# Optimization experiments

Measured on AMD Instinct MI355X. Metric: run time of the kernel, lower is better.

Reference implementation:

```python
"""Hybrid bidirectional encoder trunk (2 interleaved layers) applied to two request groups with shared weights.

Layer i uses token mixer (i mod 2): mixer 0 is a bidirectional RWKV-7 time mixer, mixer 1 is grouped 2-D Fourier (FNet) mixing followed by a linear map.
Every layer is followed by a gated MLP with a centred depthwise convolution (width 3) over positions.
Pre-RMSNorm before each sub-layer, plain residual adds, one final RMSNorm. 16 learned meta tokens are prepended and dropped from the outputs.

Inputs:  x_prompt (BATCH, SEQ, D_MODEL), x_sample (DEC_BATCH, DEC_SEQ, D_MODEL), plus weights.
Outputs: (y_prompt (BATCH, SEQ, D_MODEL), y_sample (DEC_BATCH, DEC_SEQ, D_MODEL)).
"""
import jax, jax.numpy as jnp
from jax import lax

D_MODEL = 1024
BATCH = 32
SEQ = 2048
DEPTH = 2
DEC_BATCH = 16
DEC_SEQ = 4096

N_META = 16
N_MIXERS = 2
N_RWKV = (DEPTH + 1) // 2
N_FNET = DEPTH // 2
HEAD_SIZE = 64
N_HEADS = D_MODEL // HEAD_SIZE
DECAY_LORA = 64
AAA_LORA = 64
GATE_LORA = 160
N_MU = 6
FNET_GROUPS = 8
FNET_GROUP_DIM = D_MODEL // FNET_GROUPS
D_FF = 2816
CONV_WIDTH = 3
RMS_EPS = 1e-6
GN_EPS = 64e-5


def rmsnorm(x, g):
    xf = x.astype(jnp.float32)
    y = xf * lax.rsqrt(jnp.mean(xf * xf, axis=-1, keepdims=True) + RMS_EPS)
    return (y * g.astype(jnp.float32)).astype(x.dtype)


def split_heads(z):
    return z.reshape(z.shape[:-1] + (N_HEADS, HEAD_SIZE))


def _wkv_step(S, inp):
    r, decay, k, v, avec, b = inp
    sa = jnp.einsum('bhij,bhj->bhi', S, avec)
    S = S * decay[..., None, :] + sa[..., :, None] * b[..., None, :] + v[..., :, None] * k[..., None, :]
    out = jnp.einsum('bhij,bhj->bhi', S, r)
    return S, out


def wkv_scan(r, decay, k, v, avec, b, reverse):
    B, T, H, N = r.shape
    xs = tuple(jnp.moveaxis(z, 1, 0) for z in (r, decay, k, v, avec, b))
    S0 = jnp.zeros((B, H, N, N), jnp.float32)
    _, out = lax.scan(_wkv_step, S0, xs, reverse=reverse)
    return jnp.moveaxis(out, 0, 1)


def rwkv7_time_mix(h, mu, w_rkv, w0, w1, w2, a0, a1, a2, g1, g2, k_k, k_a, r_k, gn_w, gn_b, w_o):
    B, T, D = h.shape
    f32 = jnp.float32
    hp = jnp.pad(h, ((0, 0), (1, 1), (0, 0)))
    xx = 0.5 * (hp[:, :-2] + hp[:, 2:]) - h
    xr, xw, xk, xv, xa, xg = [h + xx * mu[i] for i in range(N_MU)]
    r = xr @ w_rkv[0]
    k = xk @ w_rkv[1]
    v = xv @ w_rkv[2]
    g = jax.nn.sigmoid(xg @ g1) @ g2
    w_lin = w0[:, None, None, :] + jnp.einsum('zbtr,zrd->zbtd', jnp.tanh(jnp.einsum('btd,zdr->zbtr', xw, w1)), w2)
    w_log = -jax.nn.softplus(-w_lin.astype(f32)) - 0.5
    decay = jnp.exp(-jnp.exp(w_log))
    a = jax.nn.sigmoid((a0[:, None, None, :] + jnp.einsum('zbtr,zrd->zbtd', jnp.einsum('btd,zdr->zbtr', xa, a1), a2)).astype(f32))
    rf = split_heads(r.astype(f32))
    vf = split_heads(v.astype(f32))
    kf = k.astype(f32)
    kk = split_heads(kf * k_k.astype(f32))
    kk = kk / jnp.maximum(jnp.sqrt(jnp.sum(kk * kk, axis=-1, keepdims=True)), 1e-12)
    k_dir = split_heads(kf[None] * (1.0 + (a - 1.0) * k_a.astype(f32)))
    b_dir = kk[None] * split_heads(a)
    decay_h = split_heads(decay)
    o_fwd = wkv_scan(rf, decay_h[0], k_dir[0], vf, -kk, b_dir[0], reverse=False)
    o_bwd = wkv_scan(rf, decay_h[1], k_dir[1], vf, -kk, b_dir[1], reverse=True)
    o = o_fwd + o_bwd
    mean = jnp.mean(o, axis=-1, keepdims=True)
    var = jnp.mean(jnp.square(o - mean), axis=-1, keepdims=True)
    o = ((o - mean) * lax.rsqrt(var + GN_EPS)).reshape(B, T, D) * gn_w.astype(f32) + gn_b.astype(f32)
    bonus = jnp.sum(jnp.sum(rf[None] * k_dir * r_k.astype(f32), axis=-1, keepdims=True), axis=0)
    o = o + (bonus * vf).reshape(B, T, D)
    return (o.astype(h.dtype) * g) @ w_o


def fourier_mix(h, w_f):
    B, T, D = h.shape
    hg = h.astype(jnp.float32).reshape(B, T, FNET_GROUPS, FNET_GROUP_DIM)
    f = jnp.fft.fftn(hg, axes=(1, 3), norm='ortho').real
    return f.reshape(B, T, D).astype(h.dtype) @ w_f


def conv_glu_ffn(h, w_in, conv_w, conv_b, w_out):
    u = h @ w_in
    act_in, lin = u[..., :D_FF], u[..., D_FF:]
    p = jnp.pad(act_in, ((0, 0), (1, 1), (0, 0)))
    c = p[:, :-2] * conv_w[0] + p[:, 1:-1] * conv_w[1] + p[:, 2:] * conv_w[2] + conv_b
    return (jax.nn.silu(c) * lin) @ w_out


def trunk(x, meta_tokens, norm_mix, norm_ffn, norm_final,
          rwkv_mu, rwkv_w_rkv, rwkv_w0, rwkv_w1, rwkv_w2, rwkv_a0, rwkv_a1, rwkv_a2,
          rwkv_g1, rwkv_g2, rwkv_k_k, rwkv_k_a, rwkv_r_k, rwkv_gn_w, rwkv_gn_b, rwkv_w_o,
          fnet_w_o, ffn_w_in, ffn_conv_w, ffn_conv_b, ffn_w_out):
    B = x.shape[0]
    meta = jnp.broadcast_to(meta_tokens.astype(x.dtype)[None], (B, N_META, D_MODEL))
    h = jnp.concatenate([meta, x], axis=1)
    for i in range(DEPTH):
        hn = rmsnorm(h, norm_mix[i])
        j = i // N_MIXERS
        if i % N_MIXERS == 0:
            h = h + rwkv7_time_mix(hn, rwkv_mu[j], rwkv_w_rkv[j], rwkv_w0[j], rwkv_w1[j], rwkv_w2[j],
                                   rwkv_a0[j], rwkv_a1[j], rwkv_a2[j], rwkv_g1[j], rwkv_g2[j],
                                   rwkv_k_k[j], rwkv_k_a[j], rwkv_r_k[j], rwkv_gn_w[j], rwkv_gn_b[j], rwkv_w_o[j])
        else:
            h = h + fourier_mix(hn, fnet_w_o[j])
        h = h + conv_glu_ffn(rmsnorm(h, norm_ffn[i]), ffn_w_in[i], ffn_conv_w[i], ffn_conv_b[i], ffn_w_out[i])
    return rmsnorm(h, norm_final)[:, N_META:]


def setup_inputs(seed: int = 0) -> dict:
    key = jax.random.key(seed)
    ks = jax.random.split(key, 32)
    nrm = jax.random.normal
    D = D_MODEL
    return {
        'x_prompt': nrm(ks[0], (BATCH, SEQ, D), jnp.float32),
        'x_sample': nrm(ks[1], (DEC_BATCH, DEC_SEQ, D), jnp.float32),
        'meta_tokens': nrm(ks[2], (N_META, D), jnp.float32),
        'norm_mix': 1.0 + 0.02 * nrm(ks[3], (DEPTH, D), jnp.float32),
        'norm_ffn': 1.0 + 0.02 * nrm(ks[4], (DEPTH, D), jnp.float32),
        'norm_final': 1.0 + 0.02 * nrm(ks[5], (D,), jnp.float32),
        'rwkv_mu': jax.random.uniform(ks[6], (N_RWKV, N_MU, D), jnp.float32),
        'rwkv_w_rkv': nrm(ks[7], (N_RWKV, 3, D, D), jnp.float32) * D ** -0.5,
        'rwkv_w0': jax.random.uniform(ks[8], (N_RWKV, 2, D), jnp.float32, -5.0, 1.0),
        'rwkv_w1': nrm(ks[9], (N_RWKV, 2, D, DECAY_LORA), jnp.float32) * D ** -0.5,
        'rwkv_w2': nrm(ks[10], (N_RWKV, 2, DECAY_LORA, D), jnp.float32) * 0.1 * DECAY_LORA ** -0.5,
        'rwkv_a0': 0.5 * nrm(ks[11], (N_RWKV, 2, D), jnp.float32),
        'rwkv_a1': nrm(ks[12], (N_RWKV, 2, D, AAA_LORA), jnp.float32) * D ** -0.5,
        'rwkv_a2': nrm(ks[13], (N_RWKV, 2, AAA_LORA, D), jnp.float32) * 0.1 * AAA_LORA ** -0.5,
        'rwkv_g1': nrm(ks[14], (N_RWKV, D, GATE_LORA), jnp.float32) * D ** -0.5,
        'rwkv_g2': nrm(ks[15], (N_RWKV, GATE_LORA, D), jnp.float32) * GATE_LORA ** -0.5,
        'rwkv_k_k': 0.85 + 0.02 * nrm(ks[16], (N_RWKV, D), jnp.float32),
        'rwkv_k_a': 1.0 + 0.02 * nrm(ks[17], (N_RWKV, D), jnp.float32),
        'rwkv_r_k': 0.1 * nrm(ks[18], (N_RWKV, N_HEADS, HEAD_SIZE), jnp.float32),
        'rwkv_gn_w': 1.0 + 0.02 * nrm(ks[19], (N_RWKV, D), jnp.float32),
        'rwkv_gn_b': 0.02 * nrm(ks[20], (N_RWKV, D), jnp.float32),
        'rwkv_w_o': nrm(ks[21], (N_RWKV, D, D), jnp.float32) * D ** -0.5,
        'fnet_w_o': nrm(ks[22], (N_FNET, D, D), jnp.float32) * D ** -0.5,
        'ffn_w_in': nrm(ks[23], (DEPTH, D, 2 * D_FF), jnp.float32) * D ** -0.5,
        'ffn_conv_w': nrm(ks[24], (DEPTH, CONV_WIDTH, D_FF), jnp.float32) * CONV_WIDTH ** -0.5,
        'ffn_conv_b': 0.02 * nrm(ks[25], (DEPTH, D_FF), jnp.float32),
        'ffn_w_out': nrm(ks[26], (DEPTH, D_FF, D), jnp.float32) * D_FF ** -0.5,
    }


def reference(x_prompt, x_sample, meta_tokens, norm_mix, norm_ffn, norm_final,
              rwkv_mu, rwkv_w_rkv, rwkv_w0, rwkv_w1, rwkv_w2, rwkv_a0, rwkv_a1, rwkv_a2,
              rwkv_g1, rwkv_g2, rwkv_k_k, rwkv_k_a, rwkv_r_k, rwkv_gn_w, rwkv_gn_b, rwkv_w_o,
              fnet_w_o, ffn_w_in, ffn_conv_w, ffn_conv_b, ffn_w_out):
    y_prompt = trunk(x_prompt, meta_tokens, norm_mix, norm_ffn, norm_final,
                     rwkv_mu, rwkv_w_rkv, rwkv_w0, rwkv_w1, rwkv_w2, rwkv_a0, rwkv_a1, rwkv_a2,
                     rwkv_g1, rwkv_g2, rwkv_k_k, rwkv_k_a, rwkv_r_k, rwkv_gn_w, rwkv_gn_b, rwkv_w_o,
                     fnet_w_o, ffn_w_in, ffn_conv_w, ffn_conv_b, ffn_w_out)
    y_sample = trunk(x_sample, meta_tokens, norm_mix, norm_ffn, norm_final,
                     rwkv_mu, rwkv_w_rkv, rwkv_w0, rwkv_w1, rwkv_w2, rwkv_a0, rwkv_a1, rwkv_a2,
                     rwkv_g1, rwkv_g2, rwkv_k_k, rwkv_k_a, rwkv_r_k, rwkv_gn_w, rwkv_gn_b, rwkv_w_o,
                     fnet_w_o, ffn_w_in, ffn_conv_w, ffn_conv_b, ffn_w_out)
    return (y_prompt, y_sample)
```

## Files before the change

### kernel.hip

```cpp
#include <hip/hip_runtime.h>
#include <hip/hip_cooperative_groups.h>
#include <cstdio>
namespace cg = cooperative_groups;

#ifndef MK_PER_PHASE
#define MK_PER_PHASE 0
#endif

#define LAS __attribute__((address_space(3)))
typedef unsigned short bf16_t;
typedef short bf16x8 __attribute__((ext_vector_type(8)));
typedef float f32x4 __attribute__((ext_vector_type(4)));
typedef unsigned u32x4 __attribute__((ext_vector_type(4)));
typedef unsigned u32x2 __attribute__((ext_vector_type(2)));
typedef float f32x2 __attribute__((ext_vector_type(2)));
typedef const __attribute__((address_space(4))) unsigned* cptr;

constexpr int D = 1024, DFF = 2816, NMETA = 16;
constexpr int RP = 33024;
constexpr int MT = RP / 256;
constexpr size_t SLOT = (size_t)RP * D * 2;
constexpr int NSLOT = 13;
constexpr size_t O_WRKV = NSLOT * SLOT;
constexpr size_t O_G1 = O_WRKV + (size_t)3072 * 1024 * 2;
constexpr size_t O_W1 = O_G1 + (size_t)256 * 1024 * 2;
constexpr size_t O_A1 = O_W1 + (size_t)256 * 1024 * 2;
constexpr size_t O_L2 = O_A1 + (size_t)256 * 1024 * 2;
constexpr size_t O_G2 = O_L2 + (size_t)4096 * 256 * 2;
constexpr size_t O_WO = O_G2 + (size_t)1024 * 256 * 2;
constexpr size_t O_WF = O_WO + (size_t)1024 * 1024 * 2;
constexpr size_t O_WIN = O_WF + (size_t)1024 * 1024 * 2;
constexpr size_t O_WOUT = O_WIN + (size_t)2 * 5632 * 1024 * 2;
constexpr size_t O_CHD = O_WOUT + (size_t)2 * 1024 * 2816 * 2;
constexpr int TP_P = 2112, TP_S = 4160, MP_P = 2304, MP_S = 4352;
constexpr size_t O_DFTP = O_CHD + (size_t)2048 * 1024 * 2;
constexpr size_t O_DFTS = O_DFTP + (size_t)MP_P * 2 * TP_P * 2;
constexpr size_t O_SS = O_DFTS + (size_t)MP_S * 2 * TP_S * 2;
constexpr size_t O_RSTD = O_SS + (size_t)3 * 16 * RP * 4;
constexpr size_t O_BONUS = O_RSTD + (size_t)3 * RP * 4;
constexpr size_t O_BAR = O_BONUS + (size_t)RP * 16 * 4;
constexpr size_t WS_END = O_BAR + 16384;

struct Params { const float* in[27]; float* out; unsigned char* ws; };
struct Ctx { int g, T, nseq, R, Tp, tm; const float* x; float* y; };

__device__ __forceinline__ Ctx get_ctx(const Params& p, int g) {
    Ctx c; c.g = g;
    if (g < 2) { c.T = 2064; c.nseq = 16; c.Tp = TP_P; c.tm = 9; c.x = p.in[0] + (size_t)g * 16 * 2048 * 1024; c.y = p.out + (size_t)g * 16 * 2048 * 1024; }
    else { c.T = 4112; c.nseq = 8; c.Tp = TP_S; c.tm = 17; c.x = p.in[1] + (size_t)(g - 2) * 8 * 4096 * 1024; c.y = p.out + (size_t)32 * 2048 * 1024 + (size_t)(g - 2) * 8 * 4096 * 1024; }
    c.R = c.nseq * c.T; return c;
}
__device__ __forceinline__ int ltid() { int t = threadIdx.x; asm volatile("" : "+v"(t)); return t; }
__device__ __forceinline__ unsigned char* slot(const Params& p, int i) { return p.ws + (size_t)i * SLOT; }

__device__ __forceinline__ unsigned pk2(float lo, float hi) { unsigned r; asm volatile("v_cvt_pk_bf16_f32 %0, %1, %2" : "=v"(r) : "v"(lo), "v"(hi)); return r; }
__device__ __forceinline__ float bflo(unsigned u) { return __uint_as_float(u << 16); }
__device__ __forceinline__ float bfhi(unsigned u) { return __uint_as_float(u & 0xffff0000u); }
// ... 36 lines not shown

__device__ __forceinline__ bool next_unit(const GemmPh& P, const Params& p, const Ctx& cx, int i, Unit& u) {
    const long Lg = (long)i * P.G + P.c; if (Lg >= P.nunits) return false;
    const int L = (int)Lg; u.s = 0; u.job = 0;
    if (P.kind == K_L1) {
        const int pm = L / 15, jn = L % 15; int job, pn;
        if (jn < 12) { job = jn >> 2; pn = jn & 3; } else { job = 3 + (jn - 12); pn = 0; }
        const int aslot = job == 0 ? 1 : job == 1 ? 3 : job == 2 ? 4 : job == 3 ? 6 : job == 4 ? 2 : 5;
        u.A = (const char*)slot(p, aslot) + (size_t)pm * 256 * 2048;
        const size_t boff = job < 3 ? O_WRKV + ((size_t)job * 1024 + pn * 256) * 2048 : job == 3 ? O_G1 : job == 4 ? O_W1 : O_A1;
        u.B = (const char*)p.ws + boff; u.pm = pm; u.pn = pn; u.job = job;
    } else if (P.kind == K_L2) {
        const int pm = L / 20, jn = L % 20; const int job = jn < 16 ? 0 : 1, pn = jn < 16 ? jn : jn - 16;
        u.A = (const char*)slot(p, 10) + (job == 0 ? (size_t)RP * 512 : 0) + (size_t)pm * 256 * 512;
        u.B = (const char*)p.ws + (job == 0 ? O_L2 : O_G2) + (size_t)pn * 256 * 512; u.pm = pm; u.pn = pn; u.job = job;
    } else if (P.kind == K_RES) {
        const int pm = L >> 2, pn = L & 3;
        u.A = P.A + (size_t)pm * 256 * P.lda * 2; u.B = P.B + (size_t)pn * 256 * P.ldb * 2; u.pm = pm; u.pn = pn;
    } else if (P.kind == K_U) {
        const int pm = L / 22, pn = L % 22;
        u.A = P.A + (size_t)pm * 256 * 2048; u.B = P.B + (size_t)pn * 256 * 2048; u.pm = pm; u.pn = pn;
    } else if (P.kind == K_CH) {
        const int pn = L >> 3, pm = L & 7;
        u.A = P.A + (size_t)pm * 256 * 2048 + (pm & 3) * 512; u.B = P.B + (size_t)pn * 256 * 2048 + (pm & 3) * 512; u.pm = pm; u.pn = pn;
    } else {
        const int per = cx.tm * 4, s = L / per, rem = L % per, pm = rem >> 2, pn = rem & 3;
        u.A = P.A + (size_t)pm * 256 * P.lda * 2; u.B = P.B + ((size_t)s * 1024 + pn * 256) * P.ldb * 2; u.pm = pm; u.pn = pn; u.s = s;
    }
    return true;
}

__device__ __forceinline__ void st8(unsigned char* ptr, const f32x4 a, const f32x4 b) {
    u32x4 o; o[0] = pk2(a[0], a[1]); o[1] = pk2(a[2], a[3]); o[2] = pk2(b[0], b[1]); o[3] = pk2(b[2], b[3]); *(u32x4*)ptr = o;
}
__device__ __forceinline__ float decaymap(float w) {
    const float e = 0.6065306597f / (1.f + __expf(-w)); return __expf(-e) - 1.f;
}
__device__ __forceinline__ float act_apply(int act, float x) {
    if (act == 1) return 1.f / (1.f + __expf(-x));
    if (act == 2) return 1.f - 2.f / (__expf(2.f * x) + 1.f);
    if (act == 3) return decaymap(x);
    return x;
}

__device__ __forceinline__ float rstd16(const float* ss, int r) {
    float s = 0.f;
#pragma unroll
// ... 32 lines not shown
        unsigned char* H = P.O;
#pragma unroll
        for (int ai = 0; ai < 2; ++ai)
#pragma unroll
            for (int m = 0; m < 4; ++m) { if ((m & 1) == 0) __builtin_amdgcn_sched_barrier(0); const int r = rbase + ai * 128 + m * 16; float sq = 0.f;
#pragma unroll
                for (int bj = 0; bj < 2; ++bj) { unsigned char* ptr = H + ((size_t)r * 1024 + cbase + bj * 128) * 2;
                    const u32x4 old = *(const u32x4*)ptr; u32x4 o; const f32x4 a0 = acc[ai][bj][m][0], a1 = acc[ai][bj][m][1];
                    o[0] = pk2(bflo(old[0]) + a0[0], bfhi(old[0]) + a0[1]); o[1] = pk2(bflo(old[1]) + a0[2], bfhi(old[1]) + a0[3]);
                    o[2] = pk2(bflo(old[2]) + a1[0], bfhi(old[2]) + a1[1]); o[3] = pk2(bflo(old[3]) + a1[2], bfhi(old[3]) + a1[3]);
#pragma unroll
                    for (int i = 0; i < 4; ++i) { const float rl = bflo(o[i]), rh = bfhi(o[i]); sq += rl * rl + rh * rh; }
                    *(u32x4*)ptr = o; }
                if (P.ss) { sq += __shfl_xor(sq, 16); sq += __shfl_xor(sq, 32); if (fq == 0) P.ss[(size_t)(u.pn * 4 + wc) * RP + r] = sq; } }
    } else if (P.kind == K_U) {
#pragma unroll
        for (int ai = 0; ai < 2; ++ai)
#pragma unroll
            for (int m = 0; m < 4; ++m) { if ((m & 1) == 0) __builtin_amdgcn_sched_barrier(0); const int r = rbase + ai * 128 + m * 16; const float rs = P.ssin[r];
#pragma unroll
                for (int bj = 0; bj < 2; ++bj) st8(P.O + ((size_t)r * 5632 + cbase + bj * 128) * 2, acc[ai][bj][m][0] * rs, acc[ai][bj][m][1] * rs); }
    } else if (P.kind == K_CH) {
#pragma unroll
        for (int bj = 0; bj < 2; ++bj) { const int n0 = cbase + bj * 128; const bool ok = n0 < cx.R; const int nn = ok ? n0 : 0;
            const int s = nn / cx.T, t = nn - s * cx.T; f32x4 r0, r1;
#pragma unroll
            for (int i = 0; i < 4; ++i) { r0[i] = P.ssin[nn + i]; r1[i] = P.ssin[nn + 4 + i]; }
#pragma unroll
            for (int ai = 0; ai < 2; ++ai)
#pragma unroll
                for (int m = 0; m < 4; ++m) { if ((m & 1) == 0) __builtin_amdgcn_sched_barrier(0); const int rr = rbase + ai * 128 + m * 16; const int cs = rr >> 10, ch = rr & 1023;
                    if (ok) st8(P.O + ((((size_t)s * 1024 + ch) * 2 + cs) * cx.Tp + t) * 2, acc[ai][bj][m][0] * r0, acc[ai][bj][m][1] * r1); } }
    } else {
#pragma unroll
        for (int ai = 0; ai < 2; ++ai)
#pragma unroll
            for (int m = 0; m < 4; ++m) { if ((m & 1) == 0) __builtin_amdgcn_sched_barrier(0); const int k = rbase + ai * 128 + m * 16; const size_t row = (size_t)u.s * cx.T + k;
#pragma unroll
                for (int bj = 0; bj < 2; ++bj) if (k < cx.T) st8(P.O + (row * 1024 + cbase + bj * 128) * 2, acc[ai][bj][m][0], acc[ai][bj][m][1]); }
    }
}

template <int KIND> __device__ __forceinline__ void gemm_phase(LAS unsigned char* lds, GemmPh P, const Params& p, const Ctx& cx) {
    P.kind = KIND;
    const int tid = ltid(), wid = __builtin_amdgcn_readfirstlane(tid >> 6), lane = tid & 63, wr = wid >> 2, wc = wid & 3, fr = lane & 15, fq = lane >> 4;
    const int nt = P.K / BK;
    unsigned voffA[2], voffB[2];
#pragma unroll
    for (int i = 0; i < 2; ++i) { int R, C; stage_rc(tid * 16 + i * 8192, R, C); const int Rb = (R & ~31) + perm32(R & 31);
        voffA[i] = (unsigned)(R * P.lda + C) * 2u; voffB[i] = (unsigned)(Rb * P.ldb + C) * 2u; }
    const size_t kstep = (size_t)(BK * 2);
    const size_t hstepA = (size_t)HALF * P.lda * 2, hstepB = (size_t)HALF * P.ldb * 2;
    const unsigned ldsw = (unsigned)wid * 1024u;
    const int aoff = lds_byte(wr * 64 + fr, fq * 8), boff = lds_byte(wc * 32 + fr, fq * 8);
#define PG8_SA(b, h) (((b) * 2 + (h)) * HTB)
// ... 114 lines not shown
    tr_job(tile, p.in[22], D, D, ws + O_WF, 1024, 0, 1024, 1024, nullptr, cnt, b, G);
    for (int l = 0; l < 2; ++l) {
        tr_job(tile, p.in[23] + (size_t)l * D * 5632, D, 5632, ws + O_WIN + (size_t)l * 5632 * 1024 * 2, 1024, 0, 1024, 5632, p.in[4] + l * D, cnt, b, G);
        tr_job(tile, p.in[26] + (size_t)l * DFF * D, DFF, D, ws + O_WOUT + (size_t)l * 1024 * DFF * 2, DFF, 0, DFF, 1024, nullptr, cnt, b, G);
    }
    const size_t gt = (size_t)blockIdx.x * 512 + ltid(), NT = (size_t)gridDim.x * 512;
    const float* nm1 = p.in[3] + D;
    for (size_t e = gt; e < (size_t)2048 * 128; e += NT) {
        const int rr = (int)(e >> 7), c0 = (int)(e & 127) * 8; const int cs = rr >> 10, ch = rr & 1023; float v[8];
#pragma unroll
        for (int i = 0; i < 8; ++i) { const int c = c0 + i; float val = 0.f;
            if ((c >> 7) == (ch >> 7)) { const int m = ((ch & 127) * (c & 127)) & 127; float sn, cn; sincospif((float)m * (1.f / 64.f), &sn, &cn); val = (cs ? sn : cn) * nm1[c] * 0.08838834764831845f; }
            v[i] = val; }
        u32x4 o; o[0] = pk2(v[0], v[1]); o[1] = pk2(v[2], v[3]); o[2] = pk2(v[4], v[5]); o[3] = pk2(v[6], v[7]);
        *(u32x4*)(ws + O_CHD + e * 16) = o;
    }
    for (int ty = 0; ty < 2; ++ty) {
        const int T = ty ? 4112 : 2064, Tp = ty ? TP_S : TP_P, Mp = ty ? MP_S : MP_P; const int rowv = 2 * Tp / 8;
        unsigned char* dst = ws + (ty ? O_DFTS : O_DFTP); const float isq = rsqrtf((float)T), invT = 2.f / (float)T;
        for (size_t e = gt; e < (size_t)Mp * rowv; e += NT) {
            const int k = (int)(e / rowv), kk0 = (int)(e % rowv) * 8; float v[8];
#pragma unroll
            for (int i = 0; i < 8; ++i) { const int kk = kk0 + i; const int issin = kk >= Tp, t = issin ? kk - Tp : kk; float val = 0.f;
                if (k < T && t < T) { const int m = (int)(((long)k * t) % T); float sn, cn; sincospif((float)m * invT, &sn, &cn); val = (issin ? -sn : cn) * isq; }
                v[i] = val; }
            u32x4 o; o[0] = pk2(v[0], v[1]); o[1] = pk2(v[2], v[3]); o[2] = pk2(v[4], v[5]); o[3] = pk2(v[6], v[7]);
            *(u32x4*)(dst + e * 16) = o;
        }
    }
}

__device__ __forceinline__ void ea_load_row(const Params& p, const Ctx& c, int s, int pos, int lane, float (&v)[16]) {
    if (pos < 0 || pos >= c.T) {
#pragma unroll
        for (int i = 0; i < 16; ++i) v[i] = 0.f;
        return; }
    const float* src = pos < NMETA ? p.in[2] + (size_t)pos * D : c.x + ((size_t)s * (c.T - NMETA) + (pos - NMETA)) * D;
#pragma unroll
    for (int j = 0; j < 4; ++j) { const f32x4 t = *(const f32x4*)(src + j * 256 + lane * 4); v[4 * j] = t[0]; v[4 * j + 1] = t[1]; v[4 * j + 2] = t[2]; v[4 * j + 3] = t[3]; }
}
__device__ __forceinline__ void ea_store_row(unsigned char* base, size_t row, int lane, const float (&v)[16]) {
#pragma unroll
    for (int j = 0; j < 4; ++j) { u32x2 o; o[0] = pk2(v[4 * j], v[4 * j + 1]); o[1] = pk2(v[4 * j + 2], v[4 * j + 3]); *(u32x2*)(base + (row * 1024 + j * 256 + lane * 4) * 2) = o; }
}
__device__ __forceinline__ void ea_norm(float (&v)[16], const float (&nw)[16]) {
    float ss = 0.f;
#pragma unroll
// ... 44 lines not shown
        float k[16], a0[16], a1[16], r[16];
        load16bf(slot(p, 8), e, k); load16bf(slot(p, 3), e, a0); load16bf(slot(p, 4), e, a1); load16bf(slot(p, 7), e, r);
        float kk[16], n2 = 0.f;
#pragma unroll
        for (int i = 0; i < 16; ++i) { kk[i] = k[i] * kkw[i]; n2 += kk[i] * kk[i]; }
        n2 += __shfl_xor(n2, 1); n2 += __shfl_xor(n2, 2);
        const float inv = 1.f / fmaxf(sqrtf(n2), 1e-12f);
        float kd0[16], kd1[16], bon = 0.f;
#pragma unroll
        for (int i = 0; i < 16; ++i) { kk[i] *= inv; kd0[i] = k[i] * (1.f + (a0[i] - 1.f) * kaw[i]); kd1[i] = k[i] * (1.f + (a1[i] - 1.f) * kaw[i]);
            bon += r[i] * (kd0[i] + kd1[i]) * rkw[i]; a0[i] *= kk[i]; a1[i] *= kk[i]; }
        bon += __shfl_xor(bon, 1); bon += __shfl_xor(bon, 2);
        if ((lane & 3) == 0) bonus[(size_t)row * 16 + (lane >> 2)] = bon;
        store16bf(slot(p, 8), e, kk); store16bf(slot(p, 3), e, a0); store16bf(slot(p, 4), e, a1);
        store16bf(slot(p, 6), e, kd0); store16bf(slot(p, 10), e, kd1);
    }
}

__device__ __forceinline__ float half_sum(float x) {
    const unsigned a = __float_as_uint(x); auto r = __builtin_amdgcn_permlane32_swap(a, a, false, false);
    return __uint_as_float(r[0]) + __uint_as_float(r[1]);
}
__device__ __forceinline__ float ldbf(const unsigned char* base, int idx) { return __uint_as_float(((unsigned)((const bf16_t*)base)[idx]) << 16); }
__device__ __forceinline__ void phase_scan(LAS unsigned char* lds, const Params& p, const Ctx& c) {
    const int tid = ltid(); const int wave = __builtin_amdgcn_readfirstlane(tid >> 6), lane = tid & 63;
    const int nitem = c.nseq * 64; const int r32 = lane & 31, jh = lane >> 5;
    LAS float* wb = (LAS float*)(lds + wave * 16384);
    LAS float* oring = wb + 1024;
    for (int w = blockIdx.x + gridDim.x * wave; w < nitem; w += gridDim.x * 8) {
        const int q = w >> 1, rh = w & 1; const int dir = q & 1, hh = (q >> 1) & 15, s = q >> 5;
        const size_t e0 = (size_t)s * c.T * 1024 + hh * 64;
        const unsigned char* Rb = slot(p, 7) + e0 * 2; const unsigned char* Kkb = slot(p, 8) + e0 * 2; const unsigned char* Vb = slot(p, 9) + e0 * 2;
        const unsigned char* Ngb = slot(p, 1 + dir) + e0 * 2; const unsigned char* Bdb = slot(p, 3 + dir) + e0 * 2;
        const unsigned char* Kdb = slot(p, dir ? 10 : 6) + e0 * 2; unsigned char* Ob = slot(p, 11 + dir) + e0 * 2;
        const int vrow = rh * 32 + r32;
        const int step = dir ? -2048 : 2048; long ro = dir ? (long)(c.T - 1) * 2048 : 0;
        f32x2 S2[16];
#pragma unroll
        for (int j = 0; j < 16; ++j) S2[j] = (f32x2){0.f, 0.f};
        float xr[8][6];
#define SCAN_LD(dst, tt) do { const int _t = (tt) < c.T ? (tt) : c.T - 1; const long _r = ro0 + (long)_t * step; \
            dst[0] = ldbf(Kkb + _r, lane); dst[1] = ldbf(Ngb + _r, lane); dst[2] = ldbf(Bdb + _r, lane); dst[3] = ldbf(Kdb + _r, lane); dst[4] = ldbf(Rb + _r, lane); dst[5] = ldbf(Vb + _r, vrow); } while (0)
#define SCAN_RD4(dst, base, jj) do { dst[0] = ((const LAS f32x4*)((base) + 64))[jj]; dst[1] = ((const LAS f32x4*)((base) + 128))[jj]; dst[2] = ((const LAS f32x4*)((base) + 192))[jj]; dst[3] = ((const LAS f32x4*)((base) + 256))[jj]; \
            dst[4] = ((const LAS f32x4*)((base) + 64))[(jj) + 1]; dst[5] = ((const LAS f32x4*)((base) + 128))[(jj) + 1]; dst[6] = ((const LAS f32x4*)((base) + 192))[(jj) + 1]; dst[7] = ((const LAS f32x4*)((base) + 256))[(jj) + 1]; } while (0)
#define SCAN_UPD(src, jj) do { _Pragma("unroll") for (int _h = 0; _h < 2; ++_h) { const f32x4 g4 = src[4 * _h], b4 = src[4 * _h + 1], d4 = src[4 * _h + 2], r4 = src[4 * _h + 3]; const int _j = 2 * ((jj) + _h); \
            f32x2 s0 = S2[_j], s1 = S2[_j + 1]; \
            s0 = __builtin_elementwise_fma(s0, (f32x2){g4[0], g4[1]}, s0); s1 = __builtin_elementwise_fma(s1, (f32x2){g4[2], g4[3]}, s1); \
            s0 = __builtin_elementwise_fma(sa2, (f32x2){b4[0], b4[1]}, s0); s1 = __builtin_elementwise_fma(sa2, (f32x2){b4[2], b4[3]}, s1); \
            s0 = __builtin_elementwise_fma(v2, (f32x2){d4[0], d4[1]}, s0); s1 = __builtin_elementwise_fma(v2, (f32x2){d4[2], d4[3]}, s1); \
            S2[_j] = s0; S2[_j + 1] = s1; \
            oa0 = __builtin_elementwise_fma(s0, (f32x2){r4[0], r4[1]}, oa0); oa1 = __builtin_elementwise_fma(s1, (f32x2){r4[2], r4[3]}, oa1); } } while (0)
        const long ro0 = ro;
        { float x[6]; SCAN_LD(x, 0); wb[lane] = x[0]; wb[64 + lane] = x[1]; wb[128 + lane] = x[2]; wb[192 + lane] = x[3]; wb[256 + lane] = x[4]; xr[0][5] = x[5]; }
        float vi = xr[0][5];
#pragma unroll
        for (int k = 1; k < 8; ++k) SCAN_LD(xr[k], k);
        SCAN_LD(xr[0], 8);
        f32x4 kq[8];
#pragma unroll
        for (int j = 0; j < 8; ++j) kq[j] = ((const LAS f32x4*)(wb + jh * 32))[j];
        int fstart = 0;
        for (int tb = 0; tb < c.T; tb += 8) {
#pragma unroll
            for (int k = 0; k < 8; ++k) {
                const int t = tb + k;
                const LAS float* sb = wb + (k & 1) * 512 + jh * 32; LAS float* sn = wb + ((k + 1) & 1) * 512;
                f32x4 P[8], Q[8];
                SCAN_RD4(P, sb, 0);
                __builtin_amdgcn_sched_barrier(0);
                f32x2 a0 = (f32x2){0.f, 0.f}, a1 = (f32x2){0.f, 0.f};
#pragma unroll
                for (int j = 0; j < 8; ++j) { a0 = __builtin_elementwise_fma(S2[2 * j], (f32x2){kq[j][0], kq[j][1]}, a0); a1 = __builtin_elementwise_fma(S2[2 * j + 1], (f32x2){kq[j][2], kq[j][3]}, a1); }
                float (&xs)[6] = xr[(k + 1) & 7];
                sn[lane] = xs[0]; sn[64 + lane] = xs[1]; sn[128 + lane] = xs[2]; sn[192 + lane] = xs[3]; sn[256 + lane] = xs[4];
                const float vcur = vi; vi = xs[5];
                SCAN_LD(xs, t + 9);
                const float sa = -half_sum((a0[0] + a0[1]) + (a1[0] + a1[1]));
                const f32x2 sa2 = (f32x2){sa, sa}, v2 = (f32x2){vcur, vcur};
                f32x2 oa0 = (f32x2){0.f, 0.f}, oa1 = (f32x2){0.f, 0.f};
                SCAN_RD4(Q, sb, 2);
                __builtin_amdgcn_sched_barrier(0);
                SCAN_UPD(P, 0);
                __builtin_amdgcn_sched_barrier(0);
                SCAN_RD4(P, sb, 4);
                __builtin_amdgcn_sched_barrier(0);
                SCAN_UPD(Q, 2);
                __builtin_amdgcn_sched_barrier(0);
                SCAN_RD4(Q, sb, 6);
                __builtin_amdgcn_sched_barrier(0);
                SCAN_UPD(P, 4);
                __builtin_amdgcn_sched_barrier(0);
#pragma unroll
                for (int j = 0; j < 8; ++j) kq[j] = ((const LAS f32x4*)(sn + jh * 32))[j];
                __builtin_amdgcn_sched_barrier(0);
                SCAN_UPD(Q, 6);
                const float ov = half_sum((oa0[0] + oa0[1]) + (oa1[0] + oa1[1]));
                if (jh == 0) oring[(t & 63) * 32 + r32] = ov;
            }
            const int tend = tb + 8, nfl = tend - fstart;
            if (nfl == 64 || tend >= c.T) {
                for (int idx = lane; idx < nfl * 32; idx += 64) { const int st = idx >> 5, row = idx & 31;
                    ((bf16_t*)(Ob + ro0 + (long)(fstart + st) * step))[rh * 32 + row] = (bf16_t)(pk2(oring[idx], 0.f) & 0xffffu); }
                fstart = tend;
            }
        }
#undef SCAN_LD
#undef SCAN_RD4
#undef SCAN_UPD
    }
}

__device__ __forceinline__ void phase_postscan(const Params& p, const Ctx& c) {
    const int wave = __builtin_amdgcn_readfirstlane(ltid() >> 6), lane = ltid() & 63;
    const int gw = blockIdx.x * 8 + wave, NW = gridDim.x * 8; const int ch0 = lane * 16;
    float gw_[16], gb_[16]; load16f(p.in[19] + ch0, gw_); load16f(p.in[20] + ch0, gb_);
    const float* bonus = (const float*)(p.ws + O_BONUS);
    for (int row = gw; row < c.R; row += NW) {
        const size_t e = (size_t)row * 1024 + ch0;
        float of[16], ob[16], v[16], g[16];
        load16bf(slot(p, 11), e, of); load16bf(slot(p, 12), e, ob); load16bf(slot(p, 9), e, v); load16bf(slot(p, 5), e, g);
        float sum = 0.f;
#pragma unroll
        for (int i = 0; i < 16; ++i) { of[i] += ob[i]; sum += of[i]; }
        sum += __shfl_xor(sum, 1); sum += __shfl_xor(sum, 2); const float mean = sum * (1.f / 64.f);
        float var = 0.f;
#pragma unroll
        for (int i = 0; i < 16; ++i) { of[i] -= mean; var += of[i] * of[i]; }
        var += __shfl_xor(var, 1); var += __shfl_xor(var, 2); const float rs = rsqrtf(var * (1.f / 64.f) + 64e-5f);
        const float bon = bonus[(size_t)row * 16 + (lane >> 2)];
#pragma unroll
        for (int i = 0; i < 16; ++i) of[i] = (of[i] * rs * gw_[i] + gb_[i] + bon * v[i]) * g[i];
        store16bf(slot(p, 1), e, of);
// ... 93 lines not shown
            const unsigned og = xb_add(&bar[XB_TOP], 1u);
            const unsigned tg = og / nx;
            if (og + 1u == (tg + 1u) * nx) xb_add(&bar[XB_TOPGEN], 1u);
            else XB_SPIN(xb_ld(&bar[XB_TOPGEN]) == tg, bar);
            __builtin_amdgcn_fence(__ATOMIC_ACQUIRE, "agent");
            xb_add(&bar[XB_XGEN(b.x)], 1u);
            asm volatile("s_waitcnt vmcnt(0)" ::: "memory");
        } else {
            XB_SPIN(xb_ld(&bar[XB_XGEN(b.x)]) == gen, bar);
            __builtin_amdgcn_fence(__ATOMIC_ACQUIRE, "agent");
            asm volatile("s_waitcnt vmcnt(0)" ::: "memory");
        }
    }
    __syncthreads();
}

constexpr int NSUB = 20, NPHASE = 1 + 4 * NSUB;

__device__ __forceinline__ void phase_rstd(const Params& p, int which) {
    const float* part = (const float*)(p.ws + O_SS) + (size_t)which * 16 * RP; float* rs = (float*)(p.ws + O_RSTD) + (size_t)which * RP;
    for (int r = blockIdx.x * 512 + ltid(); r < RP; r += gridDim.x * 512) rs[r] = rstd16(part, r);
}

__device__ __forceinline__ void run_phase(LAS unsigned char* lds, const Params& p, int ph) {
    if (ph == 0) { prep_phase(lds, p); return; }
    const int g = (ph - 1) / NSUB, sp = (ph - 1) % NSUB; const Ctx c = get_ctx(p, g);
    GemmPh P; P.G = gridDim.x; P.c = blockIdx.x; P.A = nullptr; P.B = nullptr; P.O = nullptr; P.ss = nullptr; P.ssin = nullptr; P.ldo = 0; P.kind = -1;
    float* ssb = (float*)(p.ws + O_SS); const float* rsb = (const float*)(p.ws + O_RSTD);
    switch (sp) {
    case 1: P.kind = K_L1; P.nunits = MT * 15; P.lda = 1024; P.ldb = 1024; P.K = 1024; break;
    case 2: P.kind = K_L2; P.nunits = MT * 20; P.lda = 256; P.ldb = 256; P.K = 256; break;
    case 6: P.kind = K_RES; P.nunits = MT * 4; P.lda = 1024; P.ldb = 1024; P.K = 1024; P.A = (const char*)slot(p, 1); P.B = (const char*)p.ws + O_WO; P.O = slot(p, 0); P.ss = ssb; break;
    case 8: case 16: { const int l = sp == 8 ? 0 : 1; P.kind = K_U; P.nunits = MT * 22; P.lda = 1024; P.ldb = 1024; P.K = 1024; P.A = (const char*)slot(p, 0); P.B = (const char*)p.ws + O_WIN + (size_t)l * 5632 * 1024 * 2;
        P.O = slot(p, 1); P.ssin = rsb + (l ? 2 * RP : 0); } break;
    case 10: case 18: { const int l = sp == 10 ? 0 : 1; P.kind = K_RES; P.nunits = MT * 4; P.lda = DFF; P.ldb = DFF; P.K = DFF; P.A = (const char*)slot(p, 7); P.B = (const char*)p.ws + O_WOUT + (size_t)l * 1024 * DFF * 2;
        P.O = slot(p, 0); P.ss = l ? nullptr : ssb + 16 * RP; } break;
    case 12: P.kind = K_CH; P.nunits = MT * 8; P.lda = 1024; P.ldb = 1024; P.K = 256; P.A = (const char*)p.ws + O_CHD; P.B = (const char*)slot(p, 0); P.O = slot(p, 1); P.ssin = rsb + RP; break;
    case 13: P.kind = K_TD; P.nunits = c.nseq * c.tm * 4; P.lda = 2 * c.Tp; P.ldb = 2 * c.Tp; P.K = 2 * c.Tp; P.A = (const char*)p.ws + (g < 2 ? O_DFTP : O_DFTS); P.B = (const char*)slot(p, 1); P.O = slot(p, 4); break;
    case 14: P.kind = K_RES; P.nunits = MT * 4; P.lda = 1024; P.ldb = 1024; P.K = 1024; P.A = (const char*)slot(p, 4); P.B = (const char*)p.ws + O_WF; P.O = slot(p, 0); P.ss = ssb + 2 * 16 * RP; break;
    default: break;
    }
    if (P.kind >= 0) {
        switch (P.kind) {
        case K_L1: gemm_phase<K_L1>(lds, P, p, c); break;
        case K_L2: gemm_phase<K_L2>(lds, P, p, c); break;
        case K_RES: gemm_phase<K_RES>(lds, P, p, c); break;
        case K_U: gemm_phase<K_U>(lds, P, p, c); break;
        case K_CH: gemm_phase<K_CH>(lds, P, p, c); break;
        default: gemm_phase<K_TD>(lds, P, p, c); break;
        }
        if (sp == 12) {
            const int padw = c.Tp - c.T; const size_t nrows = (size_t)c.nseq * 2048, n = nrows * padw; bf16_t* yT = (bf16_t*)slot(p, 1);
            for (size_t i = (size_t)blockIdx.x * 512 + ltid(); i < n; i += (size_t)gridDim.x * 512) { const size_t rr = i / padw; const int cc = (int)(i - rr * padw); yT[rr * c.Tp + c.T + cc] = 0; } }
        return;
    }
    if (sp == 0) phase_mix(p, c);
    else if (sp == 3) phase_prescan(p, c);
    else if (sp == 4) phase_scan(lds, p, c);
    else if (sp == 5) phase_postscan(p, c);
    else if (sp == 7 || sp == 11 || sp == 15) phase_rstd(p, sp == 7 ? 0 : sp == 11 ? 1 : 2);
    else if (sp == 9 || sp == 17) phase_glu(p, c, sp == 9 ? 0 : 1);
    else phase_final(p, c);
}

__global__ void __launch_bounds__(512, 2) mega(Params p, int ph_lo, int ph_hi) {
    extern __shared__ __attribute__((aligned(16))) unsigned char shm[];
    LAS unsigned char* lds = (LAS unsigned char*)shm;
    cg::grid_group grid = cg::this_grid();
    volatile LAS unsigned* st = (volatile LAS unsigned*)(lds + STAGE_BYTES);
    if (threadIdx.x == 0) { st[0] = 0u; st[1] = 0u; }
    __syncthreads();
    const XcdBarrier xb = xcd_barrier_post((unsigned*)(p.ws + O_BAR), st);
    for (int ph = ph_lo; ph < ph_hi; ++ph) {
        if (ph == ph_lo + 1) grid.sync();
        else if (ph > ph_lo) xcd_barrier(xb);
        run_phase(lds, p, ph);
    }
}

extern "C" void kernel_launch(void* const* d_in, const int* in_sizes, int n_in, void* d_out, int out_size, void* d_ws, size_t ws_size, hipStream_t stream) {
    static int grid = 0;
    if (grid == 0) {
        if (n_in != 27 || ws_size < WS_END) { fprintf(stderr, "kernel_launch: need 27 inputs and %zu B of workspace (got %d, %zu)\n", (size_t)WS_END, n_in, ws_size); grid = -1; return; }
// ... 23 lines not shown
```

Before: 20.79 ms.

## Fold real-input DFT symmetry into FNet mixing and parametrize WKV scan lane split

For the FNet token mixer, the RMS-normalised input is folded into even (x[t]+x[T-t]) and odd (x[t]-x[T-t]) halves before the channel DFT. That halves the padded time length (Tp) and the K dimension of the time DFT GEMM, and the DFT table keeps only the needed cosine and sine terms. The separate rstd pass and the pad-zeroing loop for that step are removed. The WKV scan is rewritten as a template with configurable rows-per-lane and lane-partition factor, so the long sample group uses a 4-way split of the state columns with permlane-based reductions, giving more parallel work items. The risks are an extra fold pass that reads each row twice, and correctness depending on how the folded halves map onto the DFT.

```diff
diff --git a/kernel.hip b/kernel.hip
--- a/kernel.hip
+++ b/kernel.hip
@@ -32,7 +32,7 @@
 constexpr size_t O_WIN = O_WF + (size_t)1024 * 1024 * 2;
 constexpr size_t O_WOUT = O_WIN + (size_t)2 * 5632 * 1024 * 2;
 constexpr size_t O_CHD = O_WOUT + (size_t)2 * 1024 * 2816 * 2;
-constexpr int TP_P = 2112, TP_S = 4160, MP_P = 2304, MP_S = 4352;
+constexpr int TP_P = 1088, TP_S = 2112, MP_P = 2304, MP_S = 4352;
 constexpr size_t O_DFTP = O_CHD + (size_t)2048 * 1024 * 2;
 constexpr size_t O_DFTS = O_DFTP + (size_t)MP_P * 2 * TP_P * 2;
 constexpr size_t O_SS = O_DFTS + (size_t)MP_S * 2 * TP_S * 2;
@@ -115,7 +115,7 @@
         u.A = P.A + (size_t)pm * 256 * 2048; u.B = P.B + (size_t)pn * 256 * 2048; u.pm = pm; u.pn = pn;
     } else if (P.kind == K_CH) {
         const int pn = L >> 3, pm = L & 7;
-        u.A = P.A + (size_t)pm * 256 * 2048 + (pm & 3) * 512; u.B = P.B + (size_t)pn * 256 * 2048 + (pm & 3) * 512; u.pm = pm; u.pn = pn;
+        u.A = P.A + (size_t)pm * 256 * 2048 + (pm & 3) * 512; u.B = (const char*)slot(p, pm < 4 ? 5 : 6) + (size_t)pn * 256 * 2048 + (pm & 3) * 512; u.pm = pm; u.pn = pn;
     } else {
         const int per = cx.tm * 4, s = L / per, rem = L % per, pm = rem >> 2, pn = rem & 3;
         u.A = P.A + (size_t)pm * 256 * P.lda * 2; u.B = P.B + ((size_t)s * 1024 + pn * 256) * P.ldb * 2; u.pm = pm; u.pn = pn; u.s = s;
@@ -194,15 +194,12 @@
                 for (int bj = 0; bj < 2; ++bj) st8(P.O + ((size_t)r * 5632 + cbase + bj * 128) * 2, acc[ai][bj][m][0] * rs, acc[ai][bj][m][1] * rs); }
     } else if (P.kind == K_CH) {
 #pragma unroll
-        for (int bj = 0; bj < 2; ++bj) { const int n0 = cbase + bj * 128; const bool ok = n0 < cx.R; const int nn = ok ? n0 : 0;
-            const int s = nn / cx.T, t = nn - s * cx.T; f32x4 r0, r1;
-#pragma unroll
-            for (int i = 0; i < 4; ++i) { r0[i] = P.ssin[nn + i]; r1[i] = P.ssin[nn + 4 + i]; }
+        for (int bj = 0; bj < 2; ++bj) { const int n0 = cbase + bj * 128; const int s = n0 / cx.Tp, t = n0 - s * cx.Tp;
 #pragma unroll
             for (int ai = 0; ai < 2; ++ai)
 #pragma unroll
                 for (int m = 0; m < 4; ++m) { if ((m & 1) == 0) __builtin_amdgcn_sched_barrier(0); const int rr = rbase + ai * 128 + m * 16; const int cs = rr >> 10, ch = rr & 1023;
-                    if (ok) st8(P.O + ((((size_t)s * 1024 + ch) * 2 + cs) * cx.Tp + t) * 2, acc[ai][bj][m][0] * r0, acc[ai][bj][m][1] * r1); } }
+                    st8(P.O + ((((size_t)s * 1024 + ch) * 2 + cs) * cx.Tp + t) * 2, acc[ai][bj][m][0], acc[ai][bj][m][1]); } }
     } else {
 #pragma unroll
         for (int ai = 0; ai < 2; ++ai)
@@ -363,7 +360,7 @@
             const int k = (int)(e / rowv), kk0 = (int)(e % rowv) * 8; float v[8];
 #pragma unroll
             for (int i = 0; i < 8; ++i) { const int kk = kk0 + i; const int issin = kk >= Tp, t = issin ? kk - Tp : kk; float val = 0.f;
-                if (k < T && t < T) { const int m = (int)(((long)k * t) % T); float sn, cn; sincospif((float)m * invT, &sn, &cn); val = (issin ? -sn : cn) * isq; }
+                if (k < T && (issin ? (t >= 1 && t <= T / 2 - 1) : (t <= T / 2))) { const int m = (int)(((long)k * t) % T); float sn, cn; sincospif((float)m * invT, &sn, &cn); val = (issin ? -sn : cn) * isq; }
                 v[i] = val; }
             u32x4 o; o[0] = pk2(v[0], v[1]); o[1] = pk2(v[2], v[3]); o[2] = pk2(v[4], v[5]); o[3] = pk2(v[6], v[7]);
             *(u32x4*)(dst + e * 16) = o;
@@ -454,92 +451,107 @@
     return __uint_as_float(r[0]) + __uint_as_float(r[1]);
 }
 __device__ __forceinline__ float ldbf(const unsigned char* base, int idx) { return __uint_as_float(((unsigned)((const bf16_t*)base)[idx]) << 16); }
-__device__ __forceinline__ void phase_scan(LAS unsigned char* lds, const Params& p, const Ctx& c) {
+__device__ __forceinline__ float quarter_sum(float x) {
+    const unsigned a = __float_as_uint(x); auto r = __builtin_amdgcn_permlane16_swap(a, a, false, false);
+    return half_sum(__uint_as_float(r[0]) + __uint_as_float(r[1]));
+}
+template <int RPL, int JP, int RING>
+__device__ __forceinline__ void scan_items(LAS unsigned char* lds, const Params& p, const Ctx& c) {
+    constexpr int LR = 64 / JP, NJ = 64 / JP, ROWS = LR * RPL, WPS = 64 / ROWS, NQ = NJ / 4, BQ = RPL == 2 ? 1 : 2, NB = NQ / BQ;
     const int tid = ltid(); const int wave = __builtin_amdgcn_readfirstlane(tid >> 6), lane = tid & 63;
-    const int nitem = c.nseq * 64; const int r32 = lane & 31, jh = lane >> 5;
+    const int nitem = c.nseq * 32 * WPS; const int lr = lane % LR, jp = lane / LR;
     LAS float* wb = (LAS float*)(lds + wave * 16384);
     LAS float* oring = wb + 1024;
     for (int w = blockIdx.x + gridDim.x * wave; w < nitem; w += gridDim.x * 8) {
-        const int q = w >> 1, rh = w & 1; const int dir = q & 1, hh = (q >> 1) & 15, s = q >> 5;
+        const int q = w / WPS, rq = w % WPS; const int dir = q & 1, hh = (q >> 1) & 15, s = q >> 5;
         const size_t e0 = (size_t)s * c.T * 1024 + hh * 64;
         const unsigned char* Rb = slot(p, 7) + e0 * 2; const unsigned char* Kkb = slot(p, 8) + e0 * 2; const unsigned char* Vb = slot(p, 9) + e0 * 2;
         const unsigned char* Ngb = slot(p, 1 + dir) + e0 * 2; const unsigned char* Bdb = slot(p, 3 + dir) + e0 * 2;
         const unsigned char* Kdb = slot(p, dir ? 10 : 6) + e0 * 2; unsigned char* Ob = slot(p, 11 + dir) + e0 * 2;
-        const int vrow = rh * 32 + r32;
-        const int step = dir ? -2048 : 2048; long ro = dir ? (long)(c.T - 1) * 2048 : 0;
-        f32x2 S2[16];
-#pragma unroll
-        for (int j = 0; j < 16; ++j) S2[j] = (f32x2){0.f, 0.f};
-        float xr[8][6];
+        const int vrow0 = rq * ROWS + lr;
+        const int step = dir ? -2048 : 2048; const long ro0 = dir ? (long)(c.T - 1) * 2048 : 0;
+        f32x2 S2[RPL][NJ / 2];
+#pragma unroll
+        for (int a_ = 0; a_ < RPL; ++a_)
+#pragma unroll
+            for (int j = 0; j < NJ / 2; ++j) S2[a_][j] = (f32x2){0.f, 0.f};
+        float xr[RING][5 + RPL];
 #define SCAN_LD(dst, tt) do { const int _t = (tt) < c.T ? (tt) : c.T - 1; const long _r = ro0 + (long)_t * step; \
-            dst[0] = ldbf(Kkb + _r, lane); dst[1] = ldbf(Ngb + _r, lane); dst[2] = ldbf(Bdb + _r, lane); dst[3] = ldbf(Kdb + _r, lane); dst[4] = ldbf(Rb + _r, lane); dst[5] = ldbf(Vb + _r, vrow); } while (0)
-#define SCAN_RD4(dst, base, jj) do { dst[0] = ((const LAS f32x4*)((base) + 64))[jj]; dst[1] = ((const LAS f32x4*)((base) + 128))[jj]; dst[2] = ((const LAS f32x4*)((base) + 192))[jj]; dst[3] = ((const LAS f32x4*)((base) + 256))[jj]; \
-            dst[4] = ((const LAS f32x4*)((base) + 64))[(jj) + 1]; dst[5] = ((const LAS f32x4*)((base) + 128))[(jj) + 1]; dst[6] = ((const LAS f32x4*)((base) + 192))[(jj) + 1]; dst[7] = ((const LAS f32x4*)((base) + 256))[(jj) + 1]; } while (0)
-#define SCAN_UPD(src, jj) do { _Pragma("unroll") for (int _h = 0; _h < 2; ++_h) { const f32x4 g4 = src[4 * _h], b4 = src[4 * _h + 1], d4 = src[4 * _h + 2], r4 = src[4 * _h + 3]; const int _j = 2 * ((jj) + _h); \
-            f32x2 s0 = S2[_j], s1 = S2[_j + 1]; \
-            s0 = __builtin_elementwise_fma(s0, (f32x2){g4[0], g4[1]}, s0); s1 = __builtin_elementwise_fma(s1, (f32x2){g4[2], g4[3]}, s1); \
-            s0 = __builtin_elementwise_fma(sa2, (f32x2){b4[0], b4[1]}, s0); s1 = __builtin_elementwise_fma(sa2, (f32x2){b4[2], b4[3]}, s1); \
-            s0 = __builtin_elementwise_fma(v2, (f32x2){d4[0], d4[1]}, s0); s1 = __builtin_elementwise_fma(v2, (f32x2){d4[2], d4[3]}, s1); \
-            S2[_j] = s0; S2[_j + 1] = s1; \
-            oa0 = __builtin_elementwise_fma(s0, (f32x2){r4[0], r4[1]}, oa0); oa1 = __builtin_elementwise_fma(s1, (f32x2){r4[2], r4[3]}, oa1); } } while (0)
-        const long ro0 = ro;
-        { float x[6]; SCAN_LD(x, 0); wb[lane] = x[0]; wb[64 + lane] = x[1]; wb[128 + lane] = x[2]; wb[192 + lane] = x[3]; wb[256 + lane] = x[4]; xr[0][5] = x[5]; }
-        float vi = xr[0][5];
-#pragma unroll
-        for (int k = 1; k < 8; ++k) SCAN_LD(xr[k], k);
-        SCAN_LD(xr[0], 8);
-        f32x4 kq[8];
-#pragma unroll
-        for (int j = 0; j < 8; ++j) kq[j] = ((const LAS f32x4*)(wb + jh * 32))[j];
+            dst[0] = ldbf(Kkb + _r, lane); dst[1] = ldbf(Ngb + _r, lane); dst[2] = ldbf(Bdb + _r, lane); dst[3] = ldbf(Kdb + _r, lane); dst[4] = ldbf(Rb + _r, lane); \
+            _Pragma("unroll") for (int _a = 0; _a < RPL; ++_a) dst[5 + _a] = ldbf(Vb + _r, vrow0 + _a * LR); } while (0)
+#define SCAN_RD4(dst, base, jj) do { _Pragma("unroll") for (int _h = 0; _h < BQ; ++_h) { dst[4 * _h] = ((const LAS f32x4*)((base) + 64))[(jj) + _h]; dst[4 * _h + 1] = ((const LAS f32x4*)((base) + 128))[(jj) + _h]; \
+            dst[4 * _h + 2] = ((const LAS f32x4*)((base) + 192))[(jj) + _h]; dst[4 * _h + 3] = ((const LAS f32x4*)((base) + 256))[(jj) + _h]; } } while (0)
+        float vi[RPL];
+        { float x[5 + RPL]; SCAN_LD(x, 0); wb[lane] = x[0]; wb[64 + lane] = x[1]; wb[128 + lane] = x[2]; wb[192 + lane] = x[3]; wb[256 + lane] = x[4];
+#pragma unroll
+          for (int a_ = 0; a_ < RPL; ++a_) vi[a_] = x[5 + a_]; }
+#pragma unroll
+        for (int k = 1; k < RING; ++k) SCAN_LD(xr[k], k);
+        SCAN_LD(xr[0], RING);
+        f32x4 kq[NQ];
+#pragma unroll
+        for (int j = 0; j < NQ; ++j) kq[j] = ((const LAS f32x4*)(wb + jp * NJ))[j];
         int fstart = 0;
-        for (int tb = 0; tb < c.T; tb += 8) {
-#pragma unroll
-            for (int k = 0; k < 8; ++k) {
+        for (int tb = 0; tb < c.T; tb += RING) {
+#pragma unroll
+            for (int k = 0; k < RING; ++k) {
                 const int t = tb + k;
-                const LAS float* sb = wb + (k & 1) * 512 + jh * 32; LAS float* sn = wb + ((k + 1) & 1) * 512;
-                f32x4 P[8], Q[8];
-                SCAN_RD4(P, sb, 0);
+                const LAS float* sb = wb + (k & 1) * 512 + jp * NJ; LAS float* sn = wb + ((k + 1) & 1) * 512;
+                f32x4 PQ[2][4 * BQ];
+                SCAN_RD4(PQ[0], sb, 0);
                 __builtin_amdgcn_sched_barrier(0);
-                f32x2 a0 = (f32x2){0.f, 0.f}, a1 = (f32x2){0.f, 0.f};
-#pragma unroll
-                for (int j = 0; j < 8; ++j) { a0 = __builtin_elementwise_fma(S2[2 * j], (f32x2){kq[j][0], kq[j][1]}, a0); a1 = __builtin_elementwise_fma(S2[2 * j + 1], (f32x2){kq[j][2], kq[j][3]}, a1); }
-                float (&xs)[6] = xr[(k + 1) & 7];
+                float sa[RPL];
+#pragma unroll
+                for (int a_ = 0; a_ < RPL; ++a_) { f32x2 a0 = (f32x2){0.f, 0.f}, a1 = (f32x2){0.f, 0.f};
+#pragma unroll
+                    for (int j = 0; j < NQ; ++j) { a0 = __builtin_elementwise_fma(S2[a_][2 * j], (f32x2){kq[j][0], kq[j][1]}, a0); a1 = __builtin_elementwise_fma(S2[a_][2 * j + 1], (f32x2){kq[j][2], kq[j][3]}, a1); }
+                    sa[a_] = (a0[0] + a0[1]) + (a1[0] + a1[1]); }
+                float (&xs)[5 + RPL] = xr[(k + 1) % RING];
                 sn[lane] = xs[0]; sn[64 + lane] = xs[1]; sn[128 + lane] = xs[2]; sn[192 + lane] = xs[3]; sn[256 + lane] = xs[4];
-                const float vcur = vi; vi = xs[5];
-                SCAN_LD(xs, t + 9);
-                const float sa = -half_sum((a0[0] + a0[1]) + (a1[0] + a1[1]));
-                const f32x2 sa2 = (f32x2){sa, sa}, v2 = (f32x2){vcur, vcur};
-                f32x2 oa0 = (f32x2){0.f, 0.f}, oa1 = (f32x2){0.f, 0.f};
-                SCAN_RD4(Q, sb, 2);
-                __builtin_amdgcn_sched_barrier(0);
-                SCAN_UPD(P, 0);
-                __builtin_amdgcn_sched_barrier(0);
-                SCAN_RD4(P, sb, 4);
-                __builtin_amdgcn_sched_barrier(0);
-                SCAN_UPD(Q, 2);
-                __builtin_amdgcn_sched_barrier(0);
-                SCAN_RD4(Q, sb, 6);
-                __builtin_amdgcn_sched_barrier(0);
-                SCAN_UPD(P, 4);
-                __builtin_amdgcn_sched_barrier(0);
-#pragma unroll
-                for (int j = 0; j < 8; ++j) kq[j] = ((const LAS f32x4*)(sn + jh * 32))[j];
-                __builtin_amdgcn_sched_barrier(0);
-                SCAN_UPD(Q, 6);
-                const float ov = half_sum((oa0[0] + oa0[1]) + (oa1[0] + oa1[1]));
-                if (jh == 0) oring[(t & 63) * 32 + r32] = ov;
+                float vcur[RPL];
+#pragma unroll
+                for (int a_ = 0; a_ < RPL; ++a_) { vcur[a_] = vi[a_]; vi[a_] = xs[5 + a_]; }
+                SCAN_LD(xs, t + 1 + RING);
+                f32x2 sa2[RPL], v2[RPL], oa0[RPL], oa1[RPL];
+#pragma unroll
+                for (int a_ = 0; a_ < RPL; ++a_) { const float sr = -(JP == 2 ? half_sum(sa[a_]) : quarter_sum(sa[a_])); sa2[a_] = (f32x2){sr, sr}; v2[a_] = (f32x2){vcur[a_], vcur[a_]};
+                    oa0[a_] = (f32x2){0.f, 0.f}; oa1[a_] = (f32x2){0.f, 0.f}; }
+#pragma unroll
+                for (int b_ = 0; b_ < NB; ++b_) {
+                    if (b_ + 1 < NB) { SCAN_RD4(PQ[(b_ + 1) & 1], sb, BQ * (b_ + 1)); }
+                    else {
+#pragma unroll
+                        for (int j = 0; j < NQ; ++j) kq[j] = ((const LAS f32x4*)(sn + jp * NJ))[j];
+                    }
+                    __builtin_amdgcn_sched_barrier(0);
+#pragma unroll
+                    for (int h_ = 0; h_ < BQ; ++h_) { const f32x4 g4 = PQ[b_ & 1][4 * h_], b4 = PQ[b_ & 1][4 * h_ + 1], d4 = PQ[b_ & 1][4 * h_ + 2], r4 = PQ[b_ & 1][4 * h_ + 3]; const int j_ = 2 * (BQ * b_ + h_);
+#pragma unroll
+                        for (int a_ = 0; a_ < RPL; ++a_) { f32x2 s0 = S2[a_][j_], s1 = S2[a_][j_ + 1];
+                            s0 = __builtin_elementwise_fma(s0, (f32x2){g4[0], g4[1]}, s0); s1 = __builtin_elementwise_fma(s1, (f32x2){g4[2], g4[3]}, s1);
+                            s0 = __builtin_elementwise_fma(sa2[a_], (f32x2){b4[0], b4[1]}, s0); s1 = __builtin_elementwise_fma(sa2[a_], (f32x2){b4[2], b4[3]}, s1);
+                            s0 = __builtin_elementwise_fma(v2[a_], (f32x2){d4[0], d4[1]}, s0); s1 = __builtin_elementwise_fma(v2[a_], (f32x2){d4[2], d4[3]}, s1);
+                            S2[a_][j_] = s0; S2[a_][j_ + 1] = s1;
+                            oa0[a_] = __builtin_elementwise_fma(s0, (f32x2){r4[0], r4[1]}, oa0[a_]); oa1[a_] = __builtin_elementwise_fma(s1, (f32x2){r4[2], r4[3]}, oa1[a_]); } }
+                    __builtin_amdgcn_sched_barrier(0);
+                }
+#pragma unroll
+                for (int a_ = 0; a_ < RPL; ++a_) { const float os_ = (oa0[a_][0] + oa0[a_][1]) + (oa1[a_][0] + oa1[a_][1]); const float ov = JP == 2 ? half_sum(os_) : quarter_sum(os_);
+                    if (jp == 0) oring[(t & 63) * ROWS + a_ * LR + lr] = ov; }
             }
-            const int tend = tb + 8, nfl = tend - fstart;
+            const int tend = tb + RING, nfl = tend - fstart;
             if (nfl == 64 || tend >= c.T) {
-                for (int idx = lane; idx < nfl * 32; idx += 64) { const int st = idx >> 5, row = idx & 31;
-                    ((bf16_t*)(Ob + ro0 + (long)(fstart + st) * step))[rh * 32 + row] = (bf16_t)(pk2(oring[idx], 0.f) & 0xffffu); }
+                for (int idx = lane; idx < nfl * ROWS; idx += 64) { const int st = idx / ROWS, row = idx % ROWS;
+                    ((bf16_t*)(Ob + ro0 + (long)(fstart + st) * step))[rq * ROWS + row] = (bf16_t)(pk2(oring[idx], 0.f) & 0xffffu); }
                 fstart = tend;
             }
         }
 #undef SCAN_LD
 #undef SCAN_RD4
-#undef SCAN_UPD
-    }
+    }
+}
+__device__ __forceinline__ void phase_scan(LAS unsigned char* lds, const Params& p, const Ctx& c) {
+    if (c.g < 2) scan_items<1, 2, 8>(lds, p, c); else scan_items<1, 4, 8>(lds, p, c);
 }
 
 __device__ __forceinline__ void phase_postscan(const Params& p, const Ctx& c) {
@@ -679,6 +691,31 @@
     for (int r = blockIdx.x * 512 + ltid(); r < RP; r += gridDim.x * 512) rs[r] = rstd16(part, r);
 }
 
+__device__ __forceinline__ void phase_fold(const Params& p, const Ctx& c) {
+    const int tid = ltid(); const int wave = __builtin_amdgcn_readfirstlane(tid >> 6), lane = tid & 63;
+    const int gw = blockIdx.x * 8 + wave, NW = gridDim.x * 8; const int ch0 = lane * 16;
+    const float* part = (const float*)(p.ws + O_SS) + (size_t)16 * RP;
+    const int nrow = c.nseq * c.Tp, Th = c.T / 2;
+    for (int q = gw; q < nrow; q += NW) {
+        const int s = q / c.Tp, tf = q - s * c.Tp; float oc[16], os[16];
+        if (tf > Th) {
+#pragma unroll
+            for (int i = 0; i < 16; ++i) { oc[i] = 0.f; os[i] = 0.f; }
+        } else {
+            const int r1 = s * c.T + tf; float a[16]; load16bf(slot(p, 0), (size_t)r1 * 1024 + ch0, a); const float rs1 = rsqrtf(wave_sum(lane < 16 ? part[(size_t)lane * RP + r1] : 0.f) * (1.f / 1024.f) + 1e-6f);
+            if (tf == 0 || tf == Th) {
+#pragma unroll
+                for (int i = 0; i < 16; ++i) { oc[i] = a[i] * rs1; os[i] = 0.f; }
+            } else {
+                const int r2 = s * c.T + (c.T - tf); float b[16]; load16bf(slot(p, 0), (size_t)r2 * 1024 + ch0, b); const float rs2 = rsqrtf(wave_sum(lane < 16 ? part[(size_t)lane * RP + r2] : 0.f) * (1.f / 1024.f) + 1e-6f);
+#pragma unroll
+                for (int i = 0; i < 16; ++i) { const float x = a[i] * rs1, y = b[i] * rs2; oc[i] = x + y; os[i] = x - y; }
+            }
+        }
+        store16bf(slot(p, 5), (size_t)q * 1024 + ch0, oc); store16bf(slot(p, 6), (size_t)q * 1024 + ch0, os);
+    }
+}
+
 __device__ __forceinline__ void run_phase(LAS unsigned char* lds, const Params& p, int ph) {
     if (ph == 0) { prep_phase(lds, p); return; }
     const int g = (ph - 1) / NSUB, sp = (ph - 1) % NSUB; const Ctx c = get_ctx(p, g);
@@ -692,7 +729,7 @@
         P.O = slot(p, 1); P.ssin = rsb + (l ? 2 * RP : 0); } break;
     case 10: case 18: { const int l = sp == 10 ? 0 : 1; P.kind = K_RES; P.nunits = MT * 4; P.lda = DFF; P.ldb = DFF; P.K = DFF; P.A = (const char*)slot(p, 7); P.B = (const char*)p.ws + O_WOUT + (size_t)l * 1024 * DFF * 2;
         P.O = slot(p, 0); P.ss = l ? nullptr : ssb + 16 * RP; } break;
-    case 12: P.kind = K_CH; P.nunits = MT * 8; P.lda = 1024; P.ldb = 1024; P.K = 256; P.A = (const char*)p.ws + O_CHD; P.B = (const char*)slot(p, 0); P.O = slot(p, 1); P.ssin = rsb + RP; break;
+    case 12: P.kind = K_CH; P.nunits = (c.nseq * c.Tp / 256) * 8; P.lda = 1024; P.ldb = 1024; P.K = 256; P.A = (const char*)p.ws + O_CHD; P.B = (const char*)slot(p, 5); P.O = slot(p, 1); break;
     case 13: P.kind = K_TD; P.nunits = c.nseq * c.tm * 4; P.lda = 2 * c.Tp; P.ldb = 2 * c.Tp; P.K = 2 * c.Tp; P.A = (const char*)p.ws + (g < 2 ? O_DFTP : O_DFTS); P.B = (const char*)slot(p, 1); P.O = slot(p, 4); break;
     case 14: P.kind = K_RES; P.nunits = MT * 4; P.lda = 1024; P.ldb = 1024; P.K = 1024; P.A = (const char*)slot(p, 4); P.B = (const char*)p.ws + O_WF; P.O = slot(p, 0); P.ss = ssb + 2 * 16 * RP; break;
     default: break;
@@ -706,16 +743,14 @@
         case K_CH: gemm_phase<K_CH>(lds, P, p, c); break;
         default: gemm_phase<K_TD>(lds, P, p, c); break;
         }
-        if (sp == 12) {
-            const int padw = c.Tp - c.T; const size_t nrows = (size_t)c.nseq * 2048, n = nrows * padw; bf16_t* yT = (bf16_t*)slot(p, 1);
-            for (size_t i = (size_t)blockIdx.x * 512 + ltid(); i < n; i += (size_t)gridDim.x * 512) { const size_t rr = i / padw; const int cc = (int)(i - rr * padw); yT[rr * c.Tp + c.T + cc] = 0; } }
         return;
     }
     if (sp == 0) phase_mix(p, c);
     else if (sp == 3) phase_prescan(p, c);
     else if (sp == 4) phase_scan(lds, p, c);
     else if (sp == 5) phase_postscan(p, c);
-    else if (sp == 7 || sp == 11 || sp == 15) phase_rstd(p, sp == 7 ? 0 : sp == 11 ? 1 : 2);
+    else if (sp == 11) phase_fold(p, c);
+    else if (sp == 7 || sp == 15) phase_rstd(p, sp == 7 ? 0 : 2);
     else if (sp == 9 || sp == 17) phase_glu(p, c, sp == 9 ? 0 : 1);
     else phase_final(p, c);
 }
```

After: 18.88 ms. -9.2%, faster.
